# Kernel tuning notes

Hardware: AMD Instinct MI355X
Metric: run time of the kernel (lower is better)

## Reference

```python
import math, functools
import jax, jax.numpy as jnp
from jax import lax

D_MODEL = 2048
BATCH = 32
SEQ = 256
DEPTH = 4
DEC_BATCH = 2
DEC_SEQ = 2048
PAST_LEN = 256

GRID_W = 64
HEAD_DIM = 64
N_EVEN = (DEPTH + 1) // 2
N_ODD = DEPTH // 2
A_HEADS = D_MODEL // (2 * HEAD_DIM)
A_WIDTH = A_HEADS * HEAD_DIM
A_DECAY_RANK = 64
A_ICL_RANK = 64
A_GATE_RANK = 160
A_COLS = 3 * A_WIDTH + A_GATE_RANK + 2 * A_DECAY_RANK + 2 * A_ICL_RANK
A_SPLITS = (A_WIDTH, 2 * A_WIDTH, 3 * A_WIDTH, 3 * A_WIDTH + A_GATE_RANK, 3 * A_WIDTH + A_GATE_RANK + 2 * A_DECAY_RANK)
RWKV_DECAY_SCALE = 0.6065306597126334
RWKV_GN_EPS = 64e-5
B_HEADS = D_MODEL // (2 * HEAD_DIM)
B_KDIM = 64
B_VDIM = 64
B_FDIM = B_HEADS * B_KDIM
B_WIDTH = B_HEADS * B_VDIM
B_COLS = 3 * B_FDIM + 2 * B_WIDTH
B_SPLITS = (B_FDIM, B_FDIM + B_WIDTH, B_FDIM + 2 * B_WIDTH)
HGRN_CHUNK = 16
EVEN_COLS = A_COLS + B_COLS
C_HEADS = D_MODEL // (2 * HEAD_DIM)
C_WIDTH = C_HEADS * HEAD_DIM
NA_ROWS = 8
NA_COLS = 16
D_HEADS = D_MODEL // (4 * HEAD_DIM)
D_HEAD_DIM = HEAD_DIM
D_V_DIM = 2 * D_HEAD_DIM
D_WIDTH = D_HEADS * 2 * D_HEAD_DIM
D_OUT = D_HEADS * D_V_DIM
ODD_SPLITS = (C_WIDTH, 2 * C_WIDTH, 3 * C_WIDTH, 3 * C_WIDTH + D_WIDTH, 3 * C_WIDTH + 2 * D_WIDTH)
ODD_COLS = 3 * C_WIDTH + 2 * D_WIDTH + D_OUT
Q_BLOCK = 128
ROPE_PAIRS = D_HEAD_DIM // 4
ROPE_BASE = 10000.0
D_FF = 5504
N_MOD = 9
NORM_EPS = 1e-6


def rmsnorm(x, w):
    xf = x.astype(jnp.float32)
    y = xf * lax.rsqrt(jnp.mean(xf * xf, axis=-1, keepdims=True) + NORM_EPS)
    return (y * w.astype(jnp.float32)).astype(x.dtype)


def modulate(h, shift, scale):
    return h * (1 + scale) + shift


def swiglu(h, w1, w2):
    gate, up = jnp.split(jnp.einsum('btd,df->btf', h, w1), 2, axis=-1)
    return jnp.einsum('btf,fd->btd', jax.nn.silu(gate) * up, w2)


def adaln_mod(cond, w, b):
    return jnp.einsum('bd,dm->bm', jax.nn.silu(cond), w) + b


def sandwich_layer(x, mod, norm_w, w1, w2, mixer):
    sh1, sc1, g1, sh2, sc2, g2, sh3, sc3, g3 = jnp.split(mod[:, None, :], N_MOD, axis=-1)
    x = x + 0.5 * g1 * rmsnorm(swiglu(modulate(rmsnorm(x, norm_w[0]), sh1, sc1), w1[0], w2[0]), norm_w[1])
    y, aux = mixer(modulate(rmsnorm(x, norm_w[2]), sh2, sc2))
    x = x + g2 * rmsnorm(y, norm_w[3])
    x = x + 0.5 * g3 * rmsnorm(swiglu(modulate(rmsnorm(x, norm_w[4]), sh3, sc3), w1[1], w2[1]), norm_w[5])
    return x, aux


def centred_shift(u):
    pad = jnp.pad(u, ((0, 0), (1, 1), (0, 0)))
    return 0.5 * (pad[:, :-2] + pad[:, 2:])


def with_dirs(u):
    return jnp.broadcast_to(u[:, :, None], u.shape[:2] + (2,) + u.shape[2:])


def dir_time_major(u):
    u = jnp.stack([u[:, :, 0], jnp.flip(u[:, :, 1], axis=1)], axis=2)
    return jnp.moveaxis(u, 1, 0)


def dir_time_restore(o):
    o = jnp.moveaxis(o, 0, 1)
    return jnp.stack([o[:, :, 0], jnp.flip(o[:, :, 1], axis=1)], axis=2)


def dir_chunk_major(u):
    u = jnp.stack([u[:, :, 0], jnp.flip(u[:, :, 1], axis=1)], axis=2)
    Bn, T = u.shape[:2]
    u = u.reshape((Bn, T // HGRN_CHUNK, HGRN_CHUNK) + u.shape[2:])
    return jnp.transpose(u, (1, 0, 3, 4, 2, 5))


def dir_chunk_restore(o):
    NC, Bn, _, H, L, Dv = o.shape
    o = jnp.transpose(o, (1, 0, 4, 2, 3, 5)).reshape(Bn, NC * L, 2, H, Dv)
    return jnp.stack([o[:, :, 0], jnp.flip(o[:, :, 1], axis=1)], axis=2)


def rwkv7_step(S, inp):
    r_t, w_t, k_t, v_t, kk_t, a_t = inp
    sa = jnp.einsum('bdhvk,bdhk->bdhv', S, -kk_t)
    S = S * w_t[..., None, :] + sa[..., :, None] * (kk_t * a_t)[..., None, :] + v_t[..., :, None] * k_t[..., None, :]
    return S, jnp.einsum('bdhvk,bdhk->bdhv', S, r_t)


def rwkv7_mix(ua, s0, mu, w0, w2, a0, a2, g2, kk_w, ka_w, r_k, ln_w, ln_b):
    f32 = jnp.float32
    Bn, T, _ = ua.shape
    ua = ua + mu * (centred_shift(ua) - ua)
    r, k, v, glo, wlo, alo = jnp.split(ua, A_SPLITS, axis=-1)
    wlo = wlo.reshape(Bn, T, 2, A_DECAY_RANK)
    alo = alo.reshape(Bn, T, 2, A_ICL_RANK)
    w_logit = w0 + jnp.einsum('btir,irc->btic', jnp.tanh(wlo), w2)
    decay = jnp.exp(-RWKV_DECAY_SCALE * jax.nn.sigmoid(w_logit.astype(f32)))
    a = jax.nn.sigmoid((a0 + jnp.einsum('btir,irc->btic', alo, a2)).astype(f32))
    g = jnp.einsum('btr,rc->btc', jax.nn.sigmoid(glo), g2).astype(f32)

    def heads(u):
        return u.reshape(u.shape[:-1] + (A_HEADS, HEAD_DIM))

    kk = heads((k * kk_w).astype(f32))
    kk = kk / jnp.maximum(jnp.sqrt(jnp.sum(kk * kk, axis=-1, keepdims=True)), 1e-12)
    kd = heads(k.astype(f32)[:, :, None] * (1 + (a - 1) * ka_w.astype(f32)))
    rh = heads(r.astype(f32))
    vh = heads(v.astype(f32))
    xs = (dir_time_major(with_dirs(rh)), dir_time_major(heads(decay)), dir_time_major(kd),
          dir_time_major(with_dirs(vh)), dir_time_major(with_dirs(kk)), dir_time_major(heads(a)))
    s_fin, o = lax.scan(rwkv7_step, s0.astype(f32), xs)
    o = dir_time_restore(o).sum(axis=2)
    mean = jnp.mean(o, axis=-1, keepdims=True)
    var = jnp.mean(jnp.square(o - mean), axis=-1, keepdims=True)
    o = (o - mean) * lax.rsqrt(var + RWKV_GN_EPS) * heads(ln_w.astype(f32)) + heads(ln_b.astype(f32))
    bonus = jnp.sum(rh[:, :, None] * kd * r_k.astype(f32), axis=-1, keepdims=True) * vh[:, :, None]
    o = (o + bonus.sum(axis=2)).reshape(Bn, T, A_WIDTH) * g
    return o.astype(ua.dtype), s_fin


def hgrn2_chunk_step(S, inp):
    q, k, v, lf = inp
    L = lf.shape[-2]
    b = jnp.cumsum(lf, axis=-2)
    causal = jnp.tril(jnp.ones((L, L), dtype=bool))
    rel = jnp.where(causal[:, :, None], b[..., :, None, :] - b[..., None, :, :], -jnp.inf)
    scores = jnp.einsum('bdhtk,bdhsk,bdhtsk->bdhts', q, k, jnp.exp(rel))
    o = jnp.einsum('bdhts,bdhsv->bdhtv', scores, v) + jnp.einsum('bdhtk,bdhkv->bdhtv', q * jnp.exp(b), S)
    b_end = b[..., -1:, :]
    S = jnp.exp(b_end[..., 0, :])[..., :, None] * S + jnp.einsum('bdhsk,bdhsv->bdhkv', k * jnp.exp(b_end - b), v)
    return S, o


def hgrn2_mix(ub, s0, lb, norm_w):
    f32 = jnp.float32
    Bn, T, _ = ub.shape
    q, i, g, f = jnp.split(ub, B_SPLITS, axis=-1)
    f = f.astype(f32).reshape(Bn, T, 2, B_FDIM)
    log_f = jnp.logaddexp(jnp.log(lb), jnp.log1p(-lb) + jax.nn.log_sigmoid(f))
    k = -jnp.expm1(log_f)
    qh = jax.nn.silu(q.astype(f32)).reshape(Bn, T, B_HEADS, B_KDIM)
    vh = i.astype(f32).reshape(Bn, T, B_HEADS, B_VDIM)
    kh = k.reshape(Bn, T, 2, B_HEADS, B_KDIM)
    lfh = log_f.reshape(Bn, T, 2, B_HEADS, B_KDIM)
    xs = (dir_chunk_major(with_dirs(qh)), dir_chunk_major(kh), dir_chunk_major(with_dirs(vh)), dir_chunk_major(lfh))
    s_fin, o = lax.scan(hgrn2_chunk_step, s0.astype(f32), xs)
    o = dir_chunk_restore(o).sum(axis=2)
    o = o * lax.rsqrt(jnp.mean(o * o, axis=-1, keepdims=True) + NORM_EPS) * norm_w.astype(f32).reshape(B_HEADS, B_VDIM)
    o = o.reshape(Bn, T, B_WIDTH) * jax.nn.silu(g.astype(f32))
    return o.astype(ub.dtype), s_fin


def even_mixer(h, s_rwkv0, s_hgrn0, w_in, w_out, mu, w0, w2, a0, a2, g2, kk_w, ka_w, r_k, ln_w, ln_b, lb, hgrn_norm_w):
    u = jnp.einsum('btd,dc->btc', h, w_in)
    oa, sa = rwkv7_mix(u[..., :A_COLS], s_rwkv0, mu, w0, w2, a0, a2, g2, kk_w, ka_w, r_k, ln_w, ln_b)
    ob, sb = hgrn2_mix(u[..., A_COLS:], s_hgrn0, lb, hgrn_norm_w)
    out = jnp.einsum('btc,cd->btd', jnp.concatenate([oa, ob], axis=-1), w_out)
    return out, (sa, sb)


def dense_attend(q, k, v):
    s = jnp.einsum('bqhd,bkhd->bhqk', q, k).astype(jnp.float32) * (q.shape[-1] ** -0.5)
    p = jax.nn.softmax(s, axis=-1).astype(v.dtype)
    return jnp.einsum('bhqk,bkhd->bqhd', p, v)


def diff_attend(q, k, v, lam):
    s = jnp.einsum('bqhid,bkhid->bhiqk', q, k).astype(jnp.float32) * (D_HEAD_DIM ** -0.5)
    p = jax.nn.softmax(s, axis=-1)
    a = (p[:, :, 0] - lam * p[:, :, 1]).astype(v.dtype)
    return jnp.einsum('bhqk,bkhv->bqhv', a, v)


def diff_lambda_value(lam_p, lam_init):
    lp = lam_p.astype(jnp.float32)
    return jnp.exp(jnp.sum(lp[0] * lp[1])) - jnp.exp(jnp.sum(lp[2] * lp[3])) + lam_init


def diff_finish(o, norm_w, lam_init):
    Bn, T = o.shape[:2]
    of = o.astype(jnp.float32)
    of = of * lax.rsqrt(jnp.mean(of * of, axis=-1, keepdims=True) + NORM_EPS) * norm_w.astype(jnp.float32) * (1.0 - lam_init)
    return of.reshape(Bn, T, D_OUT).astype(o.dtype)


def axial_rope_tables(T):
    pos = jnp.arange(T, dtype=jnp.int32)
    grid = jnp.stack([pos // GRID_W, pos % GRID_W], axis=-1).astype(jnp.float32)
    inv_freq = ROPE_BASE ** (-jnp.arange(ROPE_PAIRS, dtype=jnp.float32) / ROPE_PAIRS)
    ang = grid[:, :, None] * inv_freq
    return jnp.cos(ang), jnp.sin(ang)


# ... rest of the reference not shown
```

## Files before the change

kernel.hip:

```cpp
#include <hip/hip_runtime.h>
#include <cstdio>
#include <cstdint>

namespace pg8 {
#define PG8_LAS __attribute__((address_space(3)))
typedef unsigned short bf16_t;
typedef short bf16x8 __attribute__((ext_vector_type(8)));
typedef float f32x4 __attribute__((ext_vector_type(4)));
typedef unsigned u32x4 __attribute__((ext_vector_type(4)));
constexpr int BM = 256, BK = 64, HALF = 128, HTB = HALF * BK * 2, STAGE_BYTES = 8 * HTB, NXCD = 8, WGM = 4;

__host__ __device__ __forceinline__ int lds_byte(int r, int c) { const int st = (r >> 4) * 2 + (c >> 5), rr = r & 15, cc = c & 31, ob = rr * 64 + cc * 2; return st * 1024 + (ob ^ (((ob >> 9) & 1) << 5)); }
__host__ __device__ __forceinline__ void stage_rc(int b, int& R, int& C) { const int st = b / 1024, sb = b % 1024, swz = sb ^ (((sb >> 9) & 1) << 5); R = (st >> 1) * 16 + swz / 64; C = (st & 1) * 32 + (swz % 64) / 2; }
__host__ __device__ __forceinline__ int perm32(int rho) { const int n = rho >> 4, i = rho & 15; return 8 * (i >> 2) + 4 * n + (i & 3); }

struct Unit { int pm, pn, ks; };
struct Gemm { const bf16_t* A; const bf16_t* Bt; int M, N, K, kb1; };
__device__ __forceinline__ int unit_kbeg(const Gemm& g, const Unit& u) { return g.kb1 < 0 ? 128 * (u.pn >> 2) : (u.ks ? g.kb1 : 0); }
__device__ __forceinline__ int unit_nt(const Gemm& g, const Unit& u) { return g.kb1 < 0 ? (((u.pn >> 2) == 4) ? 4 : 2) : ((u.ks ? (g.K - g.kb1) : g.kb1) / BK); }

struct StaticOrder {
    int nM, nN, nwg, G, c, nN0;
    __host__ __device__ void init(int M, int N, int G_, int c_, int nsplit = 1) { nM = M / BM; nN0 = N / BM; nN = nN0 * nsplit; nwg = nM * nN; G = G_; c = c_; }
    __host__ __device__ bool next(int i, Unit& u) const {
// ... 767 lines not shown
            float* Ot = O + (size_t)(row0 + t_) * 1024;
#pragma unroll
            for (int j = 0; j < 8; ++j) {
                f32x2 sa2 = S[j][0] * kk2[0];
#pragma unroll
                for (int q = 1; q < 4; ++q) sa2 += S[j][q] * kk2[q];
                const float sa = -sum8(sa2.x + sa2.y);
                const f32x2 sav = {sa, sa}, vv2 = {vvs[j], vvs[j]};
                f32x2 o2 = {0.f, 0.f};
#pragma unroll
                for (int q = 0; q < 4; ++q) { S[j][q] = S[j][q] * w2[q] + (sav * b2[q] + vv2 * kd2[q]); o2 += S[j][q] * r2[q]; }
                Ot[8 * j] = sum8(o2.x + o2.y);
            }
        }
        if (c_ + 1 < nch) WL_STORE((c_ + 1) & 1, c_ + 1);
    }
#undef WL_LOAD
#undef WL_STORE
#pragma unroll
    for (int j = 0; j < 8; ++j) { float* so = st_out + soff + (rg + 8 * j) * 64 + kg * 8;
        *(f32x4*)so = (f32x4){S[j][0].x, S[j][0].y, S[j][1].x, S[j][1].y}; *(f32x4*)(so + 4) = (f32x4){S[j][2].x, S[j][2].y, S[j][3].x, S[j][3].y}; }
}
DEVI void scan_hgrn_wave(const EvenPtrs& P, float* st_out, int u, LAS float* wbuf, int lane) {
    const int h = u & 15, dir = (u >> 4) & 1, b = u >> 5, row0 = b * 256; constexpr int T = 256, nch = T / WCH;
    const size_t doff = (size_t)dir * M * 1024, soff = ((((size_t)b * 2 + P.li) * 2 + dir) * 16 + h) * 4096;
    const int cg = lane >> 3, kg = lane & 7;
    float* O = P.HGO + doff + h * 64 + cg;
    f32x2 S[8][4];
#pragma unroll
    for (int j = 0; j < 8; ++j)
#pragma unroll
        for (int q = 0; q < 4; ++q) S[j][q] = (f32x2){0.f, 0.f};
    const int lst = lane >> 4, lp = lane & 15, c = h * 64 + lp * 4;
    const int vp0 = ((4 * lp) & 7) * 8 + ((4 * lp) >> 3);
    f32x4 lb = {0.f, 0.f, 0.f, 0.f};
    if (P.li != 0) lb = sigmoid4(*(const f32x4*)(P.lb1 + dir * 1024 + c) - *(const f32x4*)(P.lb0 + dir * 1024 + c));
    v2u uq, uf, ui;
#define WH_LOAD(cn) do { const int s_ = (cn) * WCH + lst; const int t_ = dir ? (T - 1 - s_) : s_; const bf16* ub_ = P.U + (size_t)(row0 + t_) * EVP + ACOLS + c; \
        uq = *(const v2u*)ub_; ui = *(const v2u*)(ub_ + 1024); uf = *(const v2u*)(ub_ + 3072 + dir * 1024); } while (0)
#define WH_STORE(bs) do { LAS float* d_ = wbuf + (bs) * (WCH * 192) + lst * 192; const f32x4 q_ = bf4_to_f32(uq), i_ = bf4_to_f32(ui); \
        *(LAS f32x4*)(d_ + lp * 4) = q_ * sigmoid4(q_); *(LAS f32x4*)(d_ + 64 + lp * 4) = lb + (1.0f - lb) * sigmoid4(bf4_to_f32(uf)); \
        d_[128 + vp0] = i_.x; d_[128 + vp0 + 8] = i_.y; d_[128 + vp0 + 16] = i_.z; d_[128 + vp0 + 24] = i_.w; } while (0)
    WH_LOAD(0); WH_STORE(0);
#pragma nounroll
    for (int c_ = 0; c_ < nch; ++c_) {
        if (c_ + 1 < nch) WH_LOAD(c_ + 1);
        const LAS float* cb = wbuf + (c_ & 1) * (WCH * 192);
#pragma unroll
        for (int st = 0; st < WCH; ++st) {
            const LAS float* sp = cb + st * 192 + kg * 8;
            const f32x4 q0 = *(const LAS f32x4*)(sp), q1 = *(const LAS f32x4*)(sp + 4), f0 = *(const LAS f32x4*)(sp + 64), f1 = *(const LAS f32x4*)(sp + 68);
            const f32x4 va = *(const LAS f32x4*)(cb + st * 192 + 128 + cg * 8), vb = *(const LAS f32x4*)(cb + st * 192 + 132 + cg * 8);
            const float vvs[8] = {va.x, va.y, va.z, va.w, vb.x, vb.y, vb.z, vb.w};
            const f32x2 q2[4] = {{q0.x, q0.y}, {q0.z, q0.w}, {q1.x, q1.y}, {q1.z, q1.w}};
            const f32x2 f2[4] = {{f0.x, f0.y}, {f0.z, f0.w}, {f1.x, f1.y}, {f1.z, f1.w}};
            const int s_ = c_ * WCH + st; const int t_ = dir ? (T - 1 - s_) : s_;
            float* Ot = O + (size_t)(row0 + t_) * 1024;
#pragma unroll
            for (int j = 0; j < 8; ++j) {
                const f32x2 vv2 = {vvs[j], vvs[j]};
                f32x2 o2 = {0.f, 0.f};
#pragma unroll
                for (int q = 0; q < 4; ++q) { S[j][q] = vv2 + f2[q] * (S[j][q] - vv2); o2 += S[j][q] * q2[q]; }
                Ot[8 * j] = sum8(o2.x + o2.y);
            }
        }
        if (c_ + 1 < nch) WH_STORE((c_ + 1) & 1);
    }
#undef WH_LOAD
#undef WH_STORE
#pragma unroll
    for (int j = 0; j < 8; ++j)
#pragma unroll
        for (int q = 0; q < 4; ++q) { float* so = st_out + soff + (size_t)(kg * 8 + 2 * q) * 64 + cg + 8 * j; so[0] = S[j][q].x; so[64] = S[j][q].y; }
}
DEVI void e2_phase(const EvenPtrs& P, const float* st_rwkv, const float* st_hgrn, float* out_rwkv, float* out_hgrn, unsigned* qctr, LAS unsigned char* lds, int tid, int wave, int lane) {
    LAS float* buf = (LAS float*)lds;
    volatile LAS unsigned* slot = (volatile LAS unsigned*)(lds + 2 * SCH * 384 * 4);
    for (;;) {
        if (tid == 0) *slot = __hip_atomic_fetch_add(qctr, 1u, __ATOMIC_RELAXED, __HIP_MEMORY_SCOPE_AGENT);
        __syncthreads();
        const int task = (int)*slot;
        __syncthreads();
        if (task >= 384 + (P.li == 0 ? 512 : 256)) break;
        if (task >= 384) {
            const float* const* pt_ = (const float* const*)((KGAS unsigned char*)P.RWO - (WS_RWO - WS_PTRS));
            const float* c_ctx = pt_[0]; const float* c_lat = pt_[1]; const float* ada_w = pt_[2]; const float* ada_b = pt_[3];
            const int t2_ = launder_v(tid);
            ada_cond(c_ctx, c_lat, buf, t2_);
            ada_item(ada_w, ada_b, (float*)((KGAS unsigned char*)P.RWO - (WS_RWO - WS_MOD)), 2 * P.li + 1 + ((task - 384) >> 8), ((task - 384) & 255) * 72, buf, buf + 6144, t2_);
            continue; }
        if (task < 64) scan_rwkv_unit(P, st_rwkv, out_rwkv, task, buf, tid, wave, lane);
        else if (task < 128) scan_hgrn_unit(P, st_hgrn, out_hgrn, task - 64, buf, tid, wave, lane);
        else if (task < 256) scan_rwkv_wave(P, out_rwkv, (task - 128) * 8 + wave, buf + wave * (2 * WCH * 384), lane);
        else scan_hgrn_wave(P, out_hgrn, (task - 256) * 8 + wave, buf + wave * (2 * WCH * 384), lane);
    }
}
DEVI void e3_phase(const EvenPtrs& P, bf16* MIXO, int gw, int NGW, int lane) {
    const int hq = gw & 3, c = hq * 256 + 4 * lane;
    const f32x4 lnw = *(const f32x4*)(P.ln_w + c), lnb = *(const f32x4*)(P.ln_b + c), hnw = *(const f32x4*)(P.hg_nw + c);
    for (int it = gw; it < M * 4; it += NGW) {
        const int m = it >> 2;
        const size_t o1 = (size_t)m * 1024 + c;
        f32x4 o = *(const f32x4*)(P.RWO + o1) + *(const f32x4*)(P.RWO + (size_t)M * 1024 + o1);
        f32x4 ob = *(const f32x4*)(P.HGO + o1) + *(const f32x4*)(P.HGO + (size_t)M * 1024 + o1);
        const f32x4 vv = *(const f32x4*)(P.RWV + o1), gg = bf4_to_f32(*(const v2u*)(P.LR + (size_t)m * 5120 + 4096 + c)), ug = bf4_to_f32(*(const v2u*)(P.U + (size_t)m * EVP + ACOLS + 2048 + c));
        const float bonus = P.BONUS[(size_t)m * 16 + hq * 4 + (lane >> 4)] + P.BONUS[((size_t)M + m) * 16 + hq * 4 + (lane >> 4)];
        const float mean = sum16(hsum4(o)) * (1.0f / 64.0f);
        const f32x4 dlt = o - mean;
        const float var = sum16(hsum4(dlt * dlt)) * (1.0f / 64.0f);
        o = dlt * rsqrtf(var + 64e-5f) * lnw + lnb;
        o = (o + vv * bonus) * gg;
        const float ms = sum16(hsum4(ob * ob)) * (1.0f / 64.0f);
        ob = ob * rsqrtf(ms + NORM_EPS) * hnw * (ug * sigmoid4(ug));
        v2u w0, w1; w0.x = pk2(o.x, o.y); w0.y = pk2(o.z, o.w); w1.x = pk2(ob.x, ob.y); w1.y = pk2(ob.z, ob.w);
        *(v2u*)(MIXO + (size_t)m * D + c) = w0; *(v2u*)(MIXO + (size_t)m * D + 1024 + c) = w1;
    }
}

constexpr float QSCALE = 0.125f * LOG2E;
struct OddPtrs {
    const bf16* UB; const bf16 *CNK, *CNV, *CDK, *CDV;
    const float *rpb, *dlam, *dnw;
    int li; float lam_init;
};
DEVI int crow(int reg, int h) { return (reg & 3) + 8 * (reg >> 2) + 4 * h; }
#define MFMA32(a, b, c) __builtin_amdgcn_mfma_f32_32x32x16_bf16((a), (b), (c), 0, 0, 0)
typedef short v4i16_t __attribute__((ext_vector_type(4)));
DEVI s16x4 vtr(const LAS unsigned char* p) { return __builtin_bit_cast(s16x4, __builtin_amdgcn_ds_read_tr16_b64_v4i16((LAS v4i16_t*)p)); }
constexpr int AKP = 272, ATB = 32 * AKP;
struct NaMask { int on; int qc; int c0; int dr; int kc0; const LAS float* rpb; };
template <int DVT>
DEVI void attn_tile(f32x16 (&O)[DVT], float& m_run, float& l_run, const bf16x8 (&qf)[4], const LAS unsigned char* Kt, const LAS unsigned char* Vt, const NaMask nm, int lane) {
    const int r = lane & 31, h = lane >> 5, i16 = lane & 15, q = i16 >> 2, p = i16 & 3, blk = (lane >> 4) & 1;
    bf16x8 kf[4];
#pragma unroll
    for (int ks = 0; ks < 4; ++ks) kf[ks] = *(const LAS bf16x8*)(Kt + r * AKP + 32 * ks + 16 * h);
    f32x16 S;
#pragma unroll
    for (int i = 0; i < 16; ++i) S[i] = 0.f;
#pragma unroll
    for (int ks = 0; ks < 4; ++ks) S = MFMA32(kf[ks], qf[ks], S);
    if (nm.on) {
#pragma unroll
        for (int i = 0; i < 16; ++i) { const int kc = nm.kc0 + crow(i, h); const bool ok = (kc >= nm.c0) && (kc < nm.c0 + 16);
            int dc = kc - nm.qc + 15; dc = dc < 0 ? 0 : (dc > 30 ? 30 : dc);
            const float bias = nm.rpb[nm.dr * 31 + dc] * LOG2E;
            S[i] = ok ? S[i] + bias : -1e30f; }
    }
    float mx = S[0];
#pragma unroll
    for (int i = 1; i < 16; ++i) mx = fmaxf(mx, S[i]);
    mx = xhalf_max(mx);
    const float m_old = m_run, m_new = fmaxf(m_run, mx), alpha = __builtin_amdgcn_exp2f(m_run - m_new);
    float rs = 0.f;
#pragma unroll
    for (int i = 0; i < 16; ++i) { S[i] = __builtin_amdgcn_exp2f(S[i] - m_new); rs += S[i]; }
    rs = xhalf_sum(rs);
    l_run = l_run * alpha + rs; m_run = m_new;
    if (!__all(m_new == m_old)) {
#pragma unroll
        for (int dt = 0; dt < DVT; ++dt)
#pragma unroll
            for (int i = 0; i < 16; ++i) O[dt][i] *= alpha;
    }
    bf16x8 pf[2];
#pragma unroll
    for (int s = 0; s < 2; ++s) { v4u pk; pk.x = pk2(S[8 * s + 0], S[8 * s + 1]); pk.y = pk2(S[8 * s + 2], S[8 * s + 3]); pk.z = pk2(S[8 * s + 4], S[8 * s + 5]); pk.w = pk2(S[8 * s + 6], S[8 * s + 7]);
        pf[s] = __builtin_bit_cast(bf16x8, pk); }
    const LAS unsigned char* vb = Vt + (4 * h + q) * AKP + (16 * blk + 4 * p) * 2;
#pragma unroll
    for (int dt = 0; dt < DVT; ++dt)
#pragma unroll
        for (int s = 0; s < 2; ++s) { const s16x4 lo = vtr(vb + (16 * s) * AKP + 64 * dt), hi = vtr(vb + (16 * s + 8) * AKP + 64 * dt);
            const bf16x8 vf = __builtin_shufflevector(lo, hi, 0, 1, 2, 3, 4, 5, 6, 7);
            O[dt] = MFMA32(vf, pf[s], O[dt]); }
}
template <int NE, int DVT>
DEVI void attn_unit(f32x16 (&O)[DVT], float& m_run, float& l_run, const bf16x8 (&qf)[4], const bf16* K0, const bf16* V0, int ld0, int n0, const bf16* K1, const bf16* V1, int ld1, int n1,
                    int koffb, int na, int na_kmin, int na_gr, int na_qc, const LAS float* rpb_h, LAS unsigned char* lds, int tid, int lane) {
    const bool isV = (NE == 1) ? (tid >= 256) : false;
    const int row = (NE == 1) ? ((tid & 255) >> 3) : (tid >> 4), pc = (NE == 1) ? (tid & 7) : (tid & 15);
    v4u sa[NE], sb[NE], sc[NE];
#define AT_LOAD(st, kt_) do { const bool sg_ = (kt_) >= n0; const int kk_ = sg_ ? (kt_) - n0 : (kt_); const int ld_ = sg_ ? ld1 : ld0; const size_t ro_ = (size_t)(kk_ * 32 + row) * ld_ + pc * 8; \
        const bf16* kp_ = (sg_ ? K1 : K0) + ro_; const bf16* vp_ = (sg_ ? V1 : V0) + ro_; \
        if (NE == 1) st[0] = *(const v4u*)(isV ? vp_ : kp_); else { st[0] = *(const v4u*)kp_; st[NE - 1] = *(const v4u*)vp_; } } while (0)
#define AT_STORE(st, b_) do { LAS unsigned char* kb_ = lds + (b_) * 2 * ATB + row * AKP + pc * 16; \
        if (NE == 1) *(LAS v4u*)(kb_ + (isV ? ATB : 0)) = st[0]; else { *(LAS v4u*)kb_ = st[0]; *(LAS v4u*)(kb_ + ATB) = st[NE - 1]; } } while (0)
    const int nt = n0 + n1;
    int kr0 = na_gr - 4; kr0 = kr0 < 0 ? 0 : (kr0 > 24 ? 24 : kr0);
    int c0 = na_qc - 8; c0 = c0 < 0 ? 0 : (c0 > 48 ? 48 : c0);
    AT_LOAD(sa, 0); AT_STORE(sa, 0);
    AT_LOAD(sa, 1);
    AT_LOAD(sb, 2);
    __syncthreads();
#define AT_ITER(kt, st_store, st_load) do { \
        { const int lt_ = ((kt) + 3 < nt) ? (kt) + 3 : nt - 1; AT_LOAD(st_load, lt_); }     \
        NaMask nm{0, 0, 0, 0, 0, nullptr}; bool active = true; \
        if (na && (kt) >= n0) { const int j = (kt) - n0, krow = na_kmin + (j >> 1); active = (krow >= kr0) && (krow < kr0 + 8); nm = NaMask{1, na_qc, c0, krow - na_gr + 7, 32 * (j & 1), rpb_h}; } \
        if (active) attn_tile<DVT>(O, m_run, l_run, qf, lds + ((kt) & 1) * 2 * ATB + koffb, lds + ((kt) & 1) * 2 * ATB + ATB, nm, lane); \
        if ((kt) + 1 < nt) AT_STORE(st_store, ((kt) + 1) & 1); \
        asm volatile("s_waitcnt lgkmcnt(0)" ::: "memory"); __builtin_amdgcn_s_barrier(); asm volatile("" ::: "memory"); } while (0)
#pragma nounroll
    for (int kt = 0; kt < nt; kt += 3) {
        AT_ITER(kt, sa, sc);
        if (kt + 1 < nt) AT_ITER(kt + 1, sb, sa);
        if (kt + 2 < nt) AT_ITER(kt + 2, sc, sb);
    }
#undef AT_ITER
#undef AT_LOAD
#undef AT_STORE
}
template <int DVT>
DEVI void attn_tile64(f32x16 (&O)[DVT], float& m_run, float& l_run, const bf16x8 (&qf)[4], const LAS unsigned char* Kt, const LAS unsigned char* Vt, int lane) {
    const int r = lane & 31, h = lane >> 5, i16 = lane & 15, q = i16 >> 2, p = i16 & 3, blk = (lane >> 4) & 1;
    bf16x8 ka[4], kb[4];
#pragma unroll
    for (int ks = 0; ks < 4; ++ks) { ka[ks] = *(const LAS bf16x8*)(Kt + r * AKP + 32 * ks + 16 * h); kb[ks] = *(const LAS bf16x8*)(Kt + (32 + r) * AKP + 32 * ks + 16 * h); }
    f32x16 S0, S1;
#pragma unroll
    for (int i = 0; i < 16; ++i) { S0[i] = 0.f; S1[i] = 0.f; }
#pragma unroll
    for (int ks = 0; ks < 4; ++ks) { S0 = MFMA32(ka[ks], qf[ks], S0); S1 = MFMA32(kb[ks], qf[ks], S1); }
    float mxa = fmaxf(fmaxf(fmaxf(S0[0], S0[1]), fmaxf(S0[2], S0[3])), fmaxf(fmaxf(S0[4], S0[5]), fmaxf(S0[6], S0[7])));
    float mxb = fmaxf(fmaxf(fmaxf(S0[8], S0[9]), fmaxf(S0[10], S0[11])), fmaxf(fmaxf(S0[12], S0[13]), fmaxf(S0[14], S0[15])));
    float mxc = fmaxf(fmaxf(fmaxf(S1[0], S1[1]), fmaxf(S1[2], S1[3])), fmaxf(fmaxf(S1[4], S1[5]), fmaxf(S1[6], S1[7])));
    float mxd = fmaxf(fmaxf(fmaxf(S1[8], S1[9]), fmaxf(S1[10], S1[11])), fmaxf(fmaxf(S1[12], S1[13]), fmaxf(S1[14], S1[15])));
    const float mx = xhalf_max(fmaxf(fmaxf(mxa, mxb), fmaxf(mxc, mxd)));
    const float m_old = m_run, m_new = fmaxf(m_run, mx), alpha = __builtin_amdgcn_exp2f(m_run - m_new);
#pragma unroll
    for (int i = 0; i < 16; ++i) { S0[i] = __builtin_amdgcn_exp2f(S0[i] - m_new); S1[i] = __builtin_amdgcn_exp2f(S1[i] - m_new); }
    const float ra = ((S0[0] + S0[1]) + (S0[2] + S0[3])) + ((S0[4] + S0[5]) + (S0[6] + S0[7])), rb = ((S0[8] + S0[9]) + (S0[10] + S0[11])) + ((S0[12] + S0[13]) + (S0[14] + S0[15]));
    const float rc = ((S1[0] + S1[1]) + (S1[2] + S1[3])) + ((S1[4] + S1[5]) + (S1[6] + S1[7])), rd = ((S1[8] + S1[9]) + (S1[10] + S1[11])) + ((S1[12] + S1[13]) + (S1[14] + S1[15]));
    const float rs = xhalf_sum((ra + rb) + (rc + rd));
    l_run = l_run * alpha + rs; m_run = m_new;
    if (!__all(m_new == m_old)) {
#pragma unroll
        for (int dt = 0; dt < DVT; ++dt)
#pragma unroll
            for (int i = 0; i < 16; ++i) O[dt][i] *= alpha;
    }
    bf16x8 pf[4];
#pragma unroll
    for (int s = 0; s < 2; ++s) { v4u pa, pb;
        pa.x = pk2(S0[8 * s + 0], S0[8 * s + 1]); pa.y = pk2(S0[8 * s + 2], S0[8 * s + 3]); pa.z = pk2(S0[8 * s + 4], S0[8 * s + 5]); pa.w = pk2(S0[8 * s + 6], S0[8 * s + 7]);
        pb.x = pk2(S1[8 * s + 0], S1[8 * s + 1]); pb.y = pk2(S1[8 * s + 2], S1[8 * s + 3]); pb.z = pk2(S1[8 * s + 4], S1[8 * s + 5]); pb.w = pk2(S1[8 * s + 6], S1[8 * s + 7]);
        pf[s] = __builtin_bit_cast(bf16x8, pa); pf[2 + s] = __builtin_bit_cast(bf16x8, pb); }
    const LAS unsigned char* vb = Vt + (4 * h + q) * AKP + (16 * blk + 4 * p) * 2;
#pragma unroll
    for (int s4 = 0; s4 < 4; ++s4)
#pragma unroll
        for (int dt = 0; dt < DVT; ++dt) { const s16x4 lo = vtr(vb + (16 * s4) * AKP + 64 * dt), hi = vtr(vb + (16 * s4 + 8) * AKP + 64 * dt);
            const bf16x8 vf = __builtin_shufflevector(lo, hi, 0, 1, 2, 3, 4, 5, 6, 7);
            O[dt] = MFMA32(vf, pf[s4], O[dt]); }
}
constexpr int ATB64 = 64 * AKP;
template <int NE, int DVT>
DEVI void attn_unit64(f32x16 (&O)[DVT], float& m_run, float& l_run, const bf16x8 (&qf)[4], const bf16* K0, const bf16* V0, int ld0, int n0, const bf16* K1, const bf16* V1, int ld1, int n1,
                      int koffb, LAS unsigned char* lds, int tid, int lane) {
    const int row = (NE == 1) ? (tid >> 3) : (tid >> 4), pc = (NE == 1) ? (tid & 7) : (tid & 15);
    const int nt = n0 + n1;
    v4u ka_[NE], va_[NE], kb_[NE], vb_[NE];
#define A6_LOAD(kS, vS, kt_) do { const int kc_ = (kt_) < nt ? (kt_) : nt - 1; const bool sg_ = kc_ >= n0; const int kk_ = sg_ ? kc_ - n0 : kc_; const int ld_ = sg_ ? ld1 : ld0; \
        const bf16* kp_ = (sg_ ? K1 : K0) + (size_t)(kk_ * 64 + row) * ld_ + pc * 8; const bf16* vp_ = (sg_ ? V1 : V0) + (size_t)(kk_ * 64 + row) * ld_ + pc * 8; \
        _Pragma("unroll") for (int e_ = 0; e_ < NE; ++e_) { kS[e_] = *(const v4u*)(kp_ + (size_t)(32 * e_) * ld_); vS[e_] = *(const v4u*)(vp_ + (size_t)(32 * e_) * ld_); } } while (0)
#define A6_STORE(kS, vS, b_) do { LAS unsigned char* d_ = lds + (b_) * ATB64 + row * AKP + pc * 16; \
        _Pragma("unroll") for (int e_ = 0; e_ < NE; ++e_) { *(LAS v4u*)(d_ + (32 * e_) * AKP) = kS[e_]; *(LAS v4u*)(d_ + 2 * ATB64 + (32 * e_) * AKP) = vS[e_]; } } while (0)
#define A6_BAR() do { asm volatile("s_waitcnt lgkmcnt(0)" ::: "memory"); __builtin_amdgcn_s_barrier(); asm volatile("" ::: "memory"); } while (0)
    A6_LOAD(ka_, va_, 0); A6_STORE(ka_, va_, 0);
    A6_LOAD(ka_, va_, 1);
    A6_BAR();
#define A6_ITER(kt, kSt, vSt, kLd, vLd) do { \
        A6_LOAD(kLd, vLd, (kt) + 2); \
        attn_tile64<DVT>(O, m_run, l_run, qf, lds + ((kt) & 1) * ATB64 + koffb, lds + (2 + ((kt) & 1)) * ATB64, lane); \
        if ((kt) + 1 < nt) A6_STORE(kSt, vSt, ((kt) + 1) & 1); \
        A6_BAR(); } while (0)
#pragma nounroll
    for (int kt = 0; kt < nt; kt += 2) {
        A6_ITER(kt, ka_, va_, kb_, vb_);
        if (kt + 1 < nt) A6_ITER(kt + 1, kb_, vb_, ka_, va_);
    }
#undef A6_ITER
#undef A6_LOAD
#undef A6_STORE
#undef A6_BAR
}
DEVI void load_q(bf16x8 (&qf)[4], const bf16* Qb, int ldq, int lane) {
    const int r = lane & 31, h = lane >> 5;
#pragma unroll
    for (int ks = 0; ks < 4; ++ks) qf[ks] = *(const bf16x8*)(Qb + (size_t)r * ldq + 16 * ks + 8 * h);
}
template <int DVT> DEVI void zero_o(f32x16 (&O)[DVT]) {
#pragma unroll
    for (int dt = 0; dt < DVT; ++dt)
#pragma unroll
        for (int i = 0; i < 16; ++i) O[dt][i] = 0.f;
}
template <int DVT> DEVI void store_o(const f32x16 (&O)[DVT], float scale, bf16* out, int lane) {
    const int r = lane & 31, h = lane >> 5;
#pragma unroll
    for (int dt = 0; dt < DVT; ++dt)
#pragma unroll
        for (int g = 0; g < 4; ++g) { v2u w; w.x = pk2(O[dt][4 * g] * scale, O[dt][4 * g + 1] * scale); w.y = pk2(O[dt][4 * g + 2] * scale, O[dt][4 * g + 3] * scale);
            *(v2u*)(out + (size_t)r * D + 32 * dt + 8 * g + 4 * h) = w; }
}
DEVI void diff_combine(f32x16 (&O)[4], float inv_l, bool second, LAS float* xch, float lam, float lam_init, const float* dnw, bf16* out, int lane) {
    if (second) {
#pragma unroll
        for (int dt = 0; dt < 4; ++dt)
#pragma unroll
            for (int i = 0; i < 16; ++i) xch[(dt * 16 + i) * 64 + lane] = O[dt][i] * inv_l;
    }
    __syncthreads();
    if (!second) {
        const int r = lane & 31, h = lane >> 5;
        float ss = 0.f;
#pragma unroll
        for (int dt = 0; dt < 4; ++dt)
#pragma unroll
            for (int i = 0; i < 16; ++i) { const float v = O[dt][i] * inv_l - lam * xch[(dt * 16 + i) * 64 + lane]; O[dt][i] = v; ss += v * v; }
        ss = xhalf_sum(ss);
        const float rs = rsqrtf(ss * (1.0f / 128.0f) + NORM_EPS) * (1.0f - lam_init);
#pragma unroll
        for (int dt = 0; dt < 4; ++dt)
#pragma unroll
            for (int g = 0; g < 4; ++g) { const int dv = 32 * dt + 8 * g + 4 * h; const f32x4 nw = *(const f32x4*)(dnw + dv);
                v2u w; w.x = pk2(O[dt][4 * g] * rs * nw.x, O[dt][4 * g + 1] * rs * nw.y); w.y = pk2(O[dt][4 * g + 2] * rs * nw.z, O[dt][4 * g + 3] * rs * nw.w);
                *(v2u*)(out + (size_t)r * D + dv) = w; }
    }
    __syncthreads();
}
DEVI void o2_phase(const OddPtrs& P, bf16* MIXO, LAS unsigned char* lds, int blk, int tid, int wave, int lane) {
    LAS float* xch = (LAS float*)lds + (wave & 3) * 4096;
    const bf16* UB = P.UB;
    float lam;
    { const float p01 = wave_sum(P.dlam[lane] * P.dlam[64 + lane]), p23 = wave_sum(P.dlam[128 + lane] * P.dlam[192 + lane]); lam = __expf(p01) - __expf(p23) + P.lam_init; }
    const int sub = wave >> 2, qw = wave & 3;
    {
        lane = launder_v(lane);
        const int u = blk, qt = u & 15, h8 = (u >> 4) & 7, bs = u >> 7;
        const int mq = MP + bs * 2048 + qt * 128 + qw * 32;
        bf16x8 qf[4]; load_q(qf, UB + (size_t)mq * 6144 + 3072 + h8 * 128 + sub * 64, 6144, lane);
        f32x16 O[4]; zero_o<4>(O); float m_run = -1e30f, l_run = 0.f;
        const size_t cb = (size_t)((bs * 2 + P.li) * 256) * 1024 + h8 * 128, sb = (size_t)(MP + bs * 2048) * 6144 + h8 * 128;
        attn_unit64<2, 4>(O, m_run, l_run, qf, P.CDK + cb, P.CDV + cb, 1024, 4, UB + sb + 4096, UB + sb + 5120, 6144, 32, sub * 128, lds, tid, lane);
        diff_combine(O, 1.0f / l_run, sub == 1, xch, lam, P.lam_init, P.dnw, MIXO + (size_t)mq * D + 1024 + h8 * 128, lane);
    }
#pragma nounroll
    for (int rep = 0; rep < 2; ++rep) {
        lane = launder_v(lane);
        const int u = blk * 2 + rep, qt = u & 1, h8 = (u >> 1) & 7, b = u >> 4;
        const int mq = b * 256 + qt * 128 + qw * 32;
        bf16x8 qf[4]; load_q(qf, UB + (size_t)mq * 6144 + 3072 + h8 * 128 + sub * 64, 6144, lane);
        f32x16 O[4]; zero_o<4>(O); float m_run = -1e30f, l_run = 0.f;
        const size_t sb = (size_t)(b * 256) * 6144 + h8 * 128;
        attn_unit64<2, 4>(O, m_run, l_run, qf, UB + sb + 4096, UB + sb + 5120, 6144, 4, UB, UB, 6144, 0, sub * 128, lds, tid, lane);
        diff_combine(O, 1.0f / l_run, sub == 1, xch, lam, P.lam_init, P.dnw, MIXO + (size_t)mq * D + 1024 + h8 * 128, lane);
    }
    {
        lane = launder_v(lane);
        const int u = blk, g = u & 7, hd = (u >> 3) & 15, bs = u >> 7;
        const int gr = 4 * g + (wave >> 1), qh = wave & 1;
        const int mq = MP + bs * 2048 + gr * 64 + qh * 32;
        bf16x8 qf[4]; load_q(qf, UB + (size_t)mq * 6144 + hd * 64, 6144, lane);
        f32x16 O[2]; zero_o<2>(O); float m_run = -1e30f, l_run = 0.f;
        int kmin = 4 * g - 4; kmin = kmin < 0 ? 0 : (kmin > 24 ? 24 : kmin);
        int kmax = 4 * g + 3 - 4; kmax = (kmax < 0 ? 0 : (kmax > 24 ? 24 : kmax)) + 7;
        const size_t cb = (size_t)((bs * 2 + P.li) * 256) * 1024 + hd * 64, sb = (size_t)(MP + bs * 2048 + kmin * 64) * 6144 + hd * 64;
        LAS float* rpl = (LAS float*)(lds + 102400);
        if (tid < 465) rpl[tid] = P.rpb[hd * (15 * 31) + tid];
        __syncthreads();
        attn_unit<1, 2>(O, m_run, l_run, qf, P.CNK + cb, P.CNV + cb, 1024, 8, UB + sb + 1024, UB + sb + 2048, 6144, (kmax - kmin + 1) * 2, 0, 1, kmin, gr, qh * 32 + (lane & 31), rpl, lds, tid, lane);
        store_o<2>(O, 1.0f / l_run, MIXO + (size_t)mq * D + hd * 64, lane);
    }
#pragma nounroll
    for (int rep = 0; rep < 2; ++rep) {
        lane = launder_v(lane);
        const int u = blk * 2 + rep, hd = u & 15, b = u >> 4;
        const int mq = b * 256 + wave * 32;
        bf16x8 qf[4]; load_q(qf, UB + (size_t)mq * 6144 + hd * 64, 6144, lane);
        f32x16 O[2]; zero_o<2>(O); float m_run = -1e30f, l_run = 0.f;
        const size_t sb = (size_t)(b * 256) * 6144 + hd * 64;
        attn_unit64<1, 2>(O, m_run, l_run, qf, UB + sb + 1024, UB + sb + 2048, 6144, 4, UB, UB, 6144, 0, 0, lds, tid, lane);
        store_o<2>(O, 1.0f / l_run, MIXO + (size_t)mq * D + hd * 64, lane);
    }
}

constexpr int CW_BAR = 4096;
constexpr int PO_NORM = 0, PO_MU = 49152, PO_W0 = 56128, PO_A0 = 60224, PO_KK = 64320, PO_KA = 66368, PO_RK = 68416, PO_LNW = 70464, PO_LNB = 72512, PO_LB = 74560,
              PO_HGNW = 78656, PO_RPB = 80704, PO_DLAM = 95584, PO_DNW = 96096, PO_END = 96352;
static_assert(WS_PAR + (size_t)PO_END * 4 <= WS_MOD, "parameter block");
DEVI KGAS unsigned char* launder(KGAS unsigned char* p) { asm volatile("" : "+s"(p)); return p; }
DEVI void copy_f32(const float* src, float* dst, int n, int gtid, int NT) { for (int i = gtid; i < n; i += NT) dst[i] = src[i]; }

__global__ void __launch_bounds__(NTHR, 2) fwd_kernel(Args a) {
    extern __shared__ __attribute__((aligned(16))) unsigned char lds_raw[];
    LAS unsigned char* lds = (LAS unsigned char*)lds_raw;
    const int tid0 = threadIdx.x, blk0 = blockIdx.x, G = gridDim.x;
#define PHASE_PRE KGAS unsigned char* ws = launder(a.ws); const int tid = launder_v(tid0), blk = launder_i(blk0), lane = tid & 63, wave = __builtin_amdgcn_readfirstlane(tid >> 6), \
        gw = blk * NWAVES + wave, NGW = G * NWAVES, gtid = blk * NTHR + tid, NT = G * NTHR; (void)ws; (void)lane; (void)gw; (void)NGW; (void)gtid; (void)NT;
#define WSRC(W) WSrc W; W.w1 = a.in[13]; W.w2 = a.in[14]; W.evin = a.in[15]; W.evout = a.in[16]; W.odin = a.in[30]; W.odout = a.in[31]; W.rw2 = a.in[19]; W.ra2 = a.in[21]; W.rg2 = a.in[22];
#define CONV_CTR(l_) ((unsigned*)(ws + WS_CTL) + 9216 + 64 * ((l_) + 1))
#define CONV_TAIL(S_) do { const int rounds_ = (S_.nwg + G - 1) / G; if ((S_.nwg % G) != 0 && (rounds_ - 1) * G + blk >= S_.nwg) { WSRC(W_); convert_tail(W_, ws, l, CONV_CTR(l), 9, 1 << 30, lds, tid, wave, lane); } } while (0)
    for (int u = tid0; u < (LDS_BYTES - LDSCTL_OFF) / 4; u += NTHR) ((LAS unsigned*)(lds + LDSCTL_OFF))[u] = 0u;
    __syncthreads();
    volatile LAS unsigned* MISC = (volatile LAS unsigned*)(lds + MISC_OFF);
    (void)xcd_barrier_post((unsigned*)(a.ws + WS_CTL) + CW_BAR, MISC + 8);
#define GRID_BAR() do { XcdBarrier bar_; bar_.bar = (unsigned*)(launder(a.ws) + WS_CTL) + CW_BAR; bar_.x = xb_xcc_id(); bar_.st = (volatile LAS unsigned*)(lds + MISC_OFF) + 8; xcd_barrier(bar_); } while (0)

    {
        PHASE_PRE
        float* MOD = (float*)(ws + WS_MOD); float* ROPE = (float*)(ws + WS_ROPE); float* PAR = (float*)(ws + WS_PAR);
        if (gtid == 0) { const float** pt_ = (const float**)(ws + WS_PTRS); pt_[0] = a.in[9]; pt_[1] = a.in[2]; pt_[2] = a.in[10]; pt_[3] = a.in[11]; }
        ada_cond(a.in[9], a.in[2], (LAS float*)lds, tid);
        for (int item = blk; item < 256; item += G) ada_item(a.in[10], a.in[11], MOD, 0, item * 72, (const LAS float*)lds, (LAS float*)(lds + 24576), tid);
        if (gtid < 1024) { const int pos = gtid >> 4, pair = gtid & 15; const float inv = powf(10000.0f, -(float)pair * (1.0f / 16.0f)); float sn, cs; sincosf((float)pos * inv, &sn, &cs); ROPE[gtid * 2] = cs; ROPE[gtid * 2 + 1] = sn; }
        copy_f32(a.in[12], PAR + PO_NORM, 49152, gtid, NT); copy_f32(a.in[17], PAR + PO_MU, 6976, gtid, NT); copy_f32(a.in[18], PAR + PO_W0, 4096, gtid, NT); copy_f32(a.in[20], PAR + PO_A0, 4096, gtid, NT);
        copy_f32(a.in[23], PAR + PO_KK, 2048, gtid, NT); copy_f32(a.in[24], PAR + PO_KA, 2048, gtid, NT); copy_f32(a.in[25], PAR + PO_RK, 2048, gtid, NT); copy_f32(a.in[26], PAR + PO_LNW, 2048, gtid, NT);
        copy_f32(a.in[27], PAR + PO_LNB, 2048, gtid, NT); copy_f32(a.in[28], PAR + PO_LB, 4096, gtid, NT); copy_f32(a.in[29], PAR + PO_HGNW, 2048, gtid, NT); copy_f32(a.in[32], PAR + PO_RPB, 14880, gtid, NT);
        copy_f32(a.in[33], PAR + PO_DLAM, 512, gtid, NT); copy_f32(a.in[34], PAR + PO_DNW, 256, gtid, NT);
        for (int q = 0; q < 4; ++q) { const float* src = a.in[5 + q]; bf16* dst = (bf16*)(ws + WS_CCH) + (size_t)q * 1048576;
            for (int i = gtid; i < 262144; i += NT) { const f32x4 v = *(const f32x4*)(src + 4 * (size_t)i); v2u o; o.x = pk2(v.x, v.y); o.y = pk2(v.z, v.w); *(v2u*)(dst + 4 * (size_t)i) = o; } }
        __syncthreads();
        { WSRC(W); convert_tail(W, ws, -1, CONV_CTR(-1), 1 << 30, 1 << 30, lds, tid, wave, lane); }
    }
    GRID_BAR();
    { PHASE_PRE const float* MOD = (const float*)(ws + WS_MOD); const float* nw = (const float*)(ws + WS_PAR) + PO_NORM;
      row_phase<false, true, false, true>(a.in[0], a.in[1], nullptr, (bf16*)(ws + WS_X), (bf16*)(ws + WS_H), 0.f, MOD, 0, nw, MOD, 0, nw, lds, tid, gw, lane); }
    GRID_BAR();

#pragma nounroll
    for (int l = 0; l < 4; ++l) {
        const int li = l >> 1;
        { PHASE_PRE
          pg8::Gemm g{(const bf16*)(ws + WS_H), (const bf16*)(ws + WS_W1T) + (size_t)(l * 2) * NF1 * D, M, NF1, D, D}; pg8::StaticOrder S; S.init(M, NF1, G, blk); pg8::EpiSwiglu E{(bf16*)(ws + WS_ACT), FF};
          pg8::gemm_phase<pg8::EpiSwiglu, pg8::StaticOrder, true, true>(lds, g, S, E, tid); CONV_TAIL(S); }
        GRID_BAR();
        { PHASE_PRE
          pg8::Gemm g{(const bf16*)(ws + WS_ACT), (const bf16*)(ws + WS_W2T) + (size_t)(l * 2) * D * FF, M, D, FF, 2816}; pg8::StaticOrder S; S.init(M, D, G, blk, 2); pg8::EpiSlab E{(bf16*)(ws + WS_Y), D, (size_t)M * D};
          pg8::gemm_phase<pg8::EpiSlab, pg8::StaticOrder, true, true>(lds, g, S, E, tid); }
        GRID_BAR();
        { PHASE_PRE bf16* X = (bf16*)(ws + WS_X); const float* modl = (const float*)(ws + WS_MOD) + (size_t)l * 3 * NMOD; const float* nwl = (const float*)(ws + WS_PAR) + PO_NORM + (size_t)l * 6 * D;
          row_phase<true, true, true, true>(X, X + (size_t)MP * D, (const bf16*)(ws + WS_Y), X, (bf16*)(ws + WS_H), 0.5f, modl, 2, nwl + 1 * D, modl, 3, nwl + 2 * D, lds, tid, gw, lane); }
        GRID_BAR();
        if ((l & 1) == 0) { PHASE_PRE
          pg8::Gemm g{(const bf16*)(ws + WS_H), (const bf16*)(ws + WS_EVIN) + (size_t)li * EVP * D, M, EVP, D, D}; pg8::StaticOrder S; S.init(M, EVP, G, blk); pg8::EpiSlab E{(bf16*)(ws + WS_U), EVP, 0};
          pg8::gemm_phase<pg8::EpiSlab, pg8::StaticOrder, true, true>(lds, g, S, E, tid); CONV_TAIL(S); }
        else { PHASE_PRE
          pg8::Gemm g{(const bf16*)(ws + WS_H), (const bf16*)(ws + WS_ODIN) + (size_t)li * ODC * D, M, ODC, D, D}; pg8::StaticOrder S; S.init(M, ODC, G, blk);
          pg8::EpiOdd E{(bf16*)(ws + WS_UB), (const float*)(ws + WS_ROPE), a.out + OUT_NK, a.out + OUT_NV, a.out + OUT_DK, a.out + OUT_DV, li, QSCALE};
          pg8::gemm_phase<pg8::EpiOdd, pg8::StaticOrder, true, true>(lds, g, S, E, tid); CONV_TAIL(S); }
        GRID_BAR();
        if ((l & 1) == 0) {
#define EVEN_PTRS(P) EvenPtrs P; { KGAS unsigned char* ws = launder(a.ws); const float* PAR = (const float*)(ws + WS_PAR); \
            P.U = (const bf16*)(ws + WS_U); P.LR = (const bf16*)(ws + WS_LR); \
            P.RWV = (float*)(ws + WS_RWV); P.BONUS = (float*)(ws + WS_RWR); P.RWO = (float*)(ws + WS_RWO); P.HGO = (float*)(ws + WS_HGO); \
            P.mu = PAR + PO_MU + li * ACOLS; P.w0 = PAR + PO_W0 + li * 2048; P.a0 = PAR + PO_A0 + li * 2048; P.kk_w = PAR + PO_KK + li * 1024; P.ka_w = PAR + PO_KA + li * 1024; \
            P.r_k = PAR + PO_RK + li * 1024; P.ln_w = PAR + PO_LNW + li * 1024; P.ln_b = PAR + PO_LNB + li * 1024; P.lb0 = PAR + PO_LB; P.lb1 = PAR + PO_LB + 2048; P.hg_nw = PAR + PO_HGNW + li * 1024; P.li = li; }
            { PHASE_PRE e1a_phase((const bf16*)(ws + WS_U), (const float*)(ws + WS_PAR) + PO_MU + li * ACOLS, (bf16*)(ws + WS_L), gtid, NT); }
            GRID_BAR();
            { PHASE_PRE
              pg8::Gemm g{(const bf16*)(ws + WS_L), (const bf16*)(ws + WS_LRW) + (size_t)li * 5120 * LK, M, 5120, LK, -1}; pg8::StaticOrder S; S.init(M, 5120, G, blk); pg8::EpiSlab E{(bf16*)(ws + WS_LR), 5120, 0};
              pg8::gemm_phase<pg8::EpiSlab, pg8::StaticOrder, true, true>(lds, g, S, E, tid); }
            GRID_BAR();
            { PHASE_PRE EVEN_PTRS(P); e2_phase(P, a.in[3], a.in[4], a.out + OUT_SRW, a.out + OUT_SHG, (unsigned*)(ws + WS_CTL) + 8192 + 64 * li, lds, tid, wave, lane); }
            GRID_BAR();
            { PHASE_PRE EVEN_PTRS(P); e3_phase(P, (bf16*)(ws + WS_MIXO), gw, NGW, lane); }
            GRID_BAR();
        } else {
#define ODD_PTRS(P) OddPtrs P; { KGAS unsigned char* ws = launder(a.ws); const float* PAR = (const float*)(ws + WS_PAR); const bf16* CCH = (const bf16*)(ws + WS_CCH); \
            P.UB = (const bf16*)(ws + WS_UB); P.CNK = CCH; P.CNV = CCH + 1048576; P.CDK = CCH + 2 * 1048576; P.CDV = CCH + 3 * 1048576; \
            P.rpb = PAR + PO_RPB + li * 16 * 15 * 31; P.dlam = PAR + PO_DLAM + li * 256; P.dnw = PAR + PO_DNW + li * 128; \
            P.li = li; P.lam_init = 0.8f - 0.6f * __expf(-0.3f * (float)l); }
            { PHASE_PRE ODD_PTRS(P); o2_phase(P, (bf16*)(ws + WS_MIXO), lds, blk, tid, wave, lane); }
            GRID_BAR();
        }
        { PHASE_PRE
          const bf16* Bt = (l & 1) ? (const bf16*)(ws + WS_ODOUT) + (size_t)li * D * D : (const bf16*)(ws + WS_EVOUT) + (size_t)li * D * D;
          pg8::Gemm g{(const bf16*)(ws + WS_MIXO), Bt, M, D, D, 1024}; pg8::StaticOrder S; S.init(M, D, G, blk, 2); pg8::EpiSlab E{(bf16*)(ws + WS_Y), D, (size_t)M * D};
          pg8::gemm_phase<pg8::EpiSlab, pg8::StaticOrder, true, true>(lds, g, S, E, tid); }
        GRID_BAR();
        { PHASE_PRE bf16* X = (bf16*)(ws + WS_X); const float* modl = (const float*)(ws + WS_MOD) + (size_t)l * 3 * NMOD; const float* nwl = (const float*)(ws + WS_PAR) + PO_NORM + (size_t)l * 6 * D;
          { WSRC(W_); convert_tail(W_, ws, l, CONV_CTR(l), 1 << 30, list_w1b_end(l), lds, tid, wave, lane); }
          row_phase<true, true, true, true>(X, X + (size_t)MP * D, (const bf16*)(ws + WS_Y), X, (bf16*)(ws + WS_H), 1.0f, modl, 5, nwl + 3 * D, modl, 6, nwl + 4 * D, lds, tid, gw, lane); }
        GRID_BAR();
        { PHASE_PRE
          pg8::Gemm g{(const bf16*)(ws + WS_H), (const bf16*)(ws + WS_W1T) + (size_t)(l * 2 + 1) * NF1 * D, M, NF1, D, D}; pg8::StaticOrder S; S.init(M, NF1, G, blk); pg8::EpiSwiglu E{(bf16*)(ws + WS_ACT), FF};
          pg8::gemm_phase<pg8::EpiSwiglu, pg8::StaticOrder, true, true>(lds, g, S, E, tid); CONV_TAIL(S); }
        GRID_BAR();
        { PHASE_PRE
          pg8::Gemm g{(const bf16*)(ws + WS_ACT), (const bf16*)(ws + WS_W2T) + (size_t)(l * 2 + 1) * D * FF, M, D, FF, 2816}; pg8::StaticOrder S; S.init(M, D, G, blk, 2); pg8::EpiSlab E{(bf16*)(ws + WS_Y), D, (size_t)M * D};
          pg8::gemm_phase<pg8::EpiSlab, pg8::StaticOrder, true, true>(lds, g, S, E, tid); }
        GRID_BAR();
        { PHASE_PRE bf16* X = (bf16*)(ws + WS_X); const float* modl = (const float*)(ws + WS_MOD) + (size_t)l * 3 * NMOD; const float* nwl = (const float*)(ws + WS_PAR) + PO_NORM + (size_t)l * 6 * D;
          { WSRC(W_); convert_tail(W_, ws, l, CONV_CTR(l), 1 << 30, 1 << 30, lds, tid, wave, lane); }
          if (l < 3) row_phase<true, true, true, true>(X, X + (size_t)MP * D, (const bf16*)(ws + WS_Y), X, (bf16*)(ws + WS_H), 0.5f, modl, 8, nwl + 5 * D, modl + 3 * NMOD, 0, nwl + 6 * D, lds, tid, gw, lane);
          else row_phase<true, false, true, false>(X, X + (size_t)MP * D, (const bf16*)(ws + WS_Y), a.out + OUT_Y, nullptr, 0.5f, modl, 8, nwl + 5 * D, modl, 0, nwl, lds, tid, gw, lane); }
        if (l < 3) GRID_BAR();
// ... 24 lines not shown
```

Baseline: 9.773 ms.

## Switch neighbourhood-attention latent path to 64-wide key tiles and move layer-2 adaLN to prologue

The latent neighbourhood-attention call moves from the 32-row tile path to the 64-row tile path. The 64-row tile gains an optional mask and relative-position-bias branch, and key rows outside the 8-row window are skipped, so each active tile runs fewer, larger MFMA steps. Separately, the layer-2 adaLN modulation items leave the layer-0 scan task queue and run in the prologue instead, which shortens the scan phase but lengthens the prologue. With 64-wide tiles, more masked-out columns are computed inside each active tile.

```diff
diff --git a/kernel.hip b/kernel.hip
--- a/kernel.hip
+++ b/kernel.hip
@@ -873,13 +873,13 @@
         __syncthreads();
         const int task = (int)*slot;
         __syncthreads();
-        if (task >= 384 + (P.li == 0 ? 512 : 256)) break;
+        if (task >= 384 + 256) break;
         if (task >= 384) {
             const float* const* pt_ = (const float* const*)((KGAS unsigned char*)P.RWO - (WS_RWO - WS_PTRS));
             const float* c_ctx = pt_[0]; const float* c_lat = pt_[1]; const float* ada_w = pt_[2]; const float* ada_b = pt_[3];
             const int t2_ = launder_v(tid);
             ada_cond(c_ctx, c_lat, buf, t2_);
-            ada_item(ada_w, ada_b, (float*)((KGAS unsigned char*)P.RWO - (WS_RWO - WS_MOD)), 2 * P.li + 1 + ((task - 384) >> 8), ((task - 384) & 255) * 72, buf, buf + 6144, t2_);
+            ada_item(ada_w, ada_b, (float*)((KGAS unsigned char*)P.RWO - (WS_RWO - WS_MOD)), 2 * P.li + 1, (task - 384) * 72, buf, buf + 6144, t2_);
             continue; }
         if (task < 64) scan_rwkv_unit(P, st_rwkv, out_rwkv, task, buf, tid, wave, lane);
         else if (task < 128) scan_hgrn_unit(P, st_hgrn, out_hgrn, task - 64, buf, tid, wave, lane);
@@ -1002,8 +1002,8 @@
 #undef AT_LOAD
 #undef AT_STORE
 }
-template <int DVT>
-DEVI void attn_tile64(f32x16 (&O)[DVT], float& m_run, float& l_run, const bf16x8 (&qf)[4], const LAS unsigned char* Kt, const LAS unsigned char* Vt, int lane) {
+template <int DVT, bool MASK>
+DEVI void attn_tile64(f32x16 (&O)[DVT], float& m_run, float& l_run, const bf16x8 (&qf)[4], const LAS unsigned char* Kt, const LAS unsigned char* Vt, const NaMask nm, int lane) {
     const int r = lane & 31, h = lane >> 5, i16 = lane & 15, q = i16 >> 2, p = i16 & 3, blk = (lane >> 4) & 1;
     bf16x8 ka[4], kb[4];
 #pragma unroll
@@ -1013,6 +1013,16 @@
     for (int i = 0; i < 16; ++i) { S0[i] = 0.f; S1[i] = 0.f; }
 #pragma unroll
     for (int ks = 0; ks < 4; ++ks) { S0 = MFMA32(ka[ks], qf[ks], S0); S1 = MFMA32(kb[ks], qf[ks], S1); }
+    if (MASK && nm.on) {
+#pragma unroll
+        for (int i = 0; i < 16; ++i) { const int kc = crow(i, h); const bool ok = (kc >= nm.c0) && (kc < nm.c0 + 16);
+            int dc = kc - nm.qc + 15; dc = dc < 0 ? 0 : (dc > 30 ? 30 : dc);
+            S0[i] = ok ? S0[i] + nm.rpb[nm.dr * 31 + dc] * LOG2E : -1e30f; }
+#pragma unroll
+        for (int i = 0; i < 16; ++i) { const int kc = 32 + crow(i, h); const bool ok = (kc >= nm.c0) && (kc < nm.c0 + 16);
+            int dc = kc - nm.qc + 15; dc = dc < 0 ? 0 : (dc > 30 ? 30 : dc);
+            S1[i] = ok ? S1[i] + nm.rpb[nm.dr * 31 + dc] * LOG2E : -1e30f; }
+    }
     float mxa = fmaxf(fmaxf(fmaxf(S0[0], S0[1]), fmaxf(S0[2], S0[3])), fmaxf(fmaxf(S0[4], S0[5]), fmaxf(S0[6], S0[7])));
     float mxb = fmaxf(fmaxf(fmaxf(S0[8], S0[9]), fmaxf(S0[10], S0[11])), fmaxf(fmaxf(S0[12], S0[13]), fmaxf(S0[14], S0[15])));
     float mxc = fmaxf(fmaxf(fmaxf(S1[0], S1[1]), fmaxf(S1[2], S1[3])), fmaxf(fmaxf(S1[4], S1[5]), fmaxf(S1[6], S1[7])));
@@ -1046,9 +1056,11 @@
             O[dt] = MFMA32(vf, pf[s4], O[dt]); }
 }
 constexpr int ATB64 = 64 * AKP;
-template <int NE, int DVT>
+template <int NE, int DVT, bool NA = false>
 DEVI void attn_unit64(f32x16 (&O)[DVT], float& m_run, float& l_run, const bf16x8 (&qf)[4], const bf16* K0, const bf16* V0, int ld0, int n0, const bf16* K1, const bf16* V1, int ld1, int n1,
-                      int koffb, LAS unsigned char* lds, int tid, int lane) {
+                      int koffb, LAS unsigned char* lds, int tid, int lane, int na_kmin = 0, int na_gr = 0, int na_qc = 0, const LAS float* rpb_h = nullptr) {
+    int kr0 = na_gr - 4; kr0 = kr0 < 0 ? 0 : (kr0 > 24 ? 24 : kr0);
+    int c0 = na_qc - 8; c0 = c0 < 0 ? 0 : (c0 > 48 ? 48 : c0);
     const int row = (NE == 1) ? (tid >> 3) : (tid >> 4), pc = (NE == 1) ? (tid & 7) : (tid & 15);
     const int nt = n0 + n1;
     v4u ka_[NE], va_[NE], kb_[NE], vb_[NE];
@@ -1063,7 +1075,9 @@
     A6_BAR();
 #define A6_ITER(kt, kSt, vSt, kLd, vLd) do { \
         A6_LOAD(kLd, vLd, (kt) + 2); \
-        attn_tile64<DVT>(O, m_run, l_run, qf, lds + ((kt) & 1) * ATB64 + koffb, lds + (2 + ((kt) & 1)) * ATB64, lane); \
+        NaMask nm{0, 0, 0, 0, 0, nullptr}; bool active = true; \
+        if (NA && (kt) >= n0) { const int krow = na_kmin + ((kt) - n0); active = (krow >= kr0) && (krow < kr0 + 8); nm = NaMask{1, na_qc, c0, krow - na_gr + 7, 0, rpb_h}; } \
+        if (active) attn_tile64<DVT, NA>(O, m_run, l_run, qf, lds + ((kt) & 1) * ATB64 + koffb, lds + (2 + ((kt) & 1)) * ATB64, nm, lane); \
         if ((kt) + 1 < nt) A6_STORE(kSt, vSt, ((kt) + 1) & 1); \
         A6_BAR(); } while (0)
 #pragma nounroll
@@ -1161,7 +1175,7 @@
         LAS float* rpl = (LAS float*)(lds + 102400);
         if (tid < 465) rpl[tid] = P.rpb[hd * (15 * 31) + tid];
         __syncthreads();
-        attn_unit<1, 2>(O, m_run, l_run, qf, P.CNK + cb, P.CNV + cb, 1024, 8, UB + sb + 1024, UB + sb + 2048, 6144, (kmax - kmin + 1) * 2, 0, 1, kmin, gr, qh * 32 + (lane & 31), rpl, lds, tid, lane);
+        attn_unit64<1, 2, true>(O, m_run, l_run, qf, P.CNK + cb, P.CNV + cb, 1024, 4, UB + sb + 1024, UB + sb + 2048, 6144, kmax - kmin + 1, 0, lds, tid, lane, kmin, gr, qh * 32 + (lane & 31), rpl);
         store_o<2>(O, 1.0f / l_run, MIXO + (size_t)mq * D + hd * 64, lane);
     }
 #pragma nounroll
@@ -1204,7 +1218,7 @@
         float* MOD = (float*)(ws + WS_MOD); float* ROPE = (float*)(ws + WS_ROPE); float* PAR = (float*)(ws + WS_PAR);
         if (gtid == 0) { const float** pt_ = (const float**)(ws + WS_PTRS); pt_[0] = a.in[9]; pt_[1] = a.in[2]; pt_[2] = a.in[10]; pt_[3] = a.in[11]; }
         ada_cond(a.in[9], a.in[2], (LAS float*)lds, tid);
-        for (int item = blk; item < 256; item += G) ada_item(a.in[10], a.in[11], MOD, 0, item * 72, (const LAS float*)lds, (LAS float*)(lds + 24576), tid);
+        for (int item = blk; item < 512; item += G) ada_item(a.in[10], a.in[11], MOD, (item >> 8) * 2, (item & 255) * 72, (const LAS float*)lds, (LAS float*)(lds + 24576), tid);
         if (gtid < 1024) { const int pos = gtid >> 4, pair = gtid & 15; const float inv = powf(10000.0f, -(float)pair * (1.0f / 16.0f)); float sn, cs; sincosf((float)pos * inv, &sn, &cs); ROPE[gtid * 2] = cs; ROPE[gtid * 2 + 1] = sn; }
         copy_f32(a.in[12], PAR + PO_NORM, 49152, gtid, NT); copy_f32(a.in[17], PAR + PO_MU, 6976, gtid, NT); copy_f32(a.in[18], PAR + PO_W0, 4096, gtid, NT); copy_f32(a.in[20], PAR + PO_A0, 4096, gtid, NT);
         copy_f32(a.in[23], PAR + PO_KK, 2048, gtid, NT); copy_f32(a.in[24], PAR + PO_KA, 2048, gtid, NT); copy_f32(a.in[25], PAR + PO_RK, 2048, gtid, NT); copy_f32(a.in[26], PAR + PO_LNW, 2048, gtid, NT);
```

After: 9.719 ms (median of 2 runs). Within noise of the previous version (-0.6%).
